# Optimization experiments

Hardware: AMD Instinct MI355X
Metric: run time of the kernel (lower is better)

The kernel has to match this reference:

```python
"""Hybrid streaming-encoder residual block (DEPTH layers, parallel head groups).

Each layer: x -> RMSNorm -> ONE combined input projection whose columns are
partitioned into
  * forgetting-attention (FoX) head group: q, k, v (16 heads x 64), per-head
    forget-gate logits (16), SiLU gate path (1024)
  * Conformer convolution group: GLU pre-projection (2 x 1024), SiLU gate (1024)
FoX: per-head QK RMS-norm, logits + (c[t] - c[s]) with c = cumsum(log sigmoid(f)),
strictly causal per frame, swept in 128-query blocks.
Conv: GLU -> causal depthwise conv (width 31) -> LayerNorm over channels -> swish.
Each branch output is multiplied by SiLU(gate), branches are concatenated over
head groups, and ONE output projection maps the mixing width back to D_MODEL
(it also plays the role of the Conformer's second pointwise projection).
Residual add.

Inputs : x (BATCH, SEQ, D_MODEL) float32 plus per-layer parameters (leading DEPTH axis).
Output : (BATCH, SEQ, D_MODEL).
"""
import jax, jax.numpy as jnp
from jax import lax

D_MODEL = 1024
BATCH = 16
SEQ = 2048
DEPTH = 1

FOX_HEADS = 16
HEAD_DIM = 64
FOX_WIDTH = FOX_HEADS * HEAD_DIM
CONV_WIDTH = D_MODEL
D_MIX = FOX_WIDTH + CONV_WIDTH
CONV_KERNEL = 31
Q_BLOCK = 128
EPS = 1e-6
NEG_INF = -1e30
IN_COLS = 3 * FOX_WIDTH + FOX_HEADS + FOX_WIDTH + 2 * CONV_WIDTH + CONV_WIDTH


def rmsnorm(x, g):
    xf = x.astype(jnp.float32)
    y = xf * lax.rsqrt(jnp.mean(xf * xf, axis=-1, keepdims=True) + EPS)
    return (y * g.astype(jnp.float32)).astype(x.dtype)


def layernorm(x, g, b):
    xf = x.astype(jnp.float32)
    mu = jnp.mean(xf, axis=-1, keepdims=True)
    var = jnp.mean(jnp.square(xf - mu), axis=-1, keepdims=True)
    y = (xf - mu) * lax.rsqrt(var + EPS)
    return (y * g.astype(jnp.float32) + b.astype(jnp.float32)).astype(x.dtype)


def fox_attention(q, k, v, log_f):
    """q, k, v: (B, S, H, Dh); log_f: (B, S, H) float32 log forget gates.
    logit[t, s] = q_t.k_s / sqrt(Dh) + sum_{s<j<=t} log f_j, for s <= t."""
    S = q.shape[1]
    c = jnp.cumsum(log_f, axis=1)
    c = jnp.transpose(c, (0, 2, 1))
    scale = HEAD_DIM ** -0.5
    outs = []
    for i in range(S // Q_BLOCK):
        q0, q1 = i * Q_BLOCK, (i + 1) * Q_BLOCK
        qb = q[:, q0:q1].astype(jnp.float32)
        kb = k[:, :q1].astype(jnp.float32)
        vb = v[:, :q1]
        logits = jnp.einsum('bqhd,bkhd->bhqk', qb, kb) * scale
        decay = c[:, :, q0:q1, None] - c[:, :, None, :q1]
        qpos = jnp.arange(q0, q1)[:, None]
        kpos = jnp.arange(q1)[None, :]
        logits = jnp.where(kpos <= qpos, logits + decay, NEG_INF)
        probs = jax.nn.softmax(logits, axis=-1).astype(v.dtype)
        outs.append(jnp.einsum('bhqk,bkhd->bqhd', probs, vb))
    return jnp.concatenate(outs, axis=1)


def causal_depthwise_conv(u, w, b):
    """u: (B, S, C); w: (K, C); b: (C,). Left-padded depthwise convolution."""
    C = u.shape[-1]
    y = lax.conv_general_dilated(
        u, w.reshape(CONV_KERNEL, 1, C).astype(u.dtype),
        window_strides=(1,), padding=[(CONV_KERNEL - 1, 0)],
        dimension_numbers=('NWC', 'WIO', 'NWC'), feature_group_count=C)
    return y + b.astype(u.dtype)


def setup_inputs(seed: int = 0) -> dict:
    key = jax.random.key(seed)
    ks = jax.random.split(key, 12)
    f32 = jnp.float32
    x = jax.random.normal(ks[0], (BATCH, SEQ, D_MODEL), f32)
    norm_g = 1.0 + 0.02 * jax.random.normal(ks[1], (DEPTH, D_MODEL), f32)
    w_in = jax.random.normal(ks[2], (DEPTH, D_MODEL, IN_COLS), f32) * D_MODEL ** -0.5
    b_forget = (jnp.linspace(1.0, 5.0, FOX_HEADS, dtype=f32)[None, :]
                + 0.1 * jax.random.normal(ks[3], (DEPTH, FOX_HEADS), f32))
    q_norm_g = 1.0 + 0.02 * jax.random.normal(ks[4], (DEPTH, FOX_HEADS, HEAD_DIM), f32)
    k_norm_g = 1.0 + 0.02 * jax.random.normal(ks[5], (DEPTH, FOX_HEADS, HEAD_DIM), f32)
    conv_w = jax.random.normal(ks[6], (DEPTH, CONV_KERNEL, CONV_WIDTH), f32) * CONV_KERNEL ** -0.5
    conv_b = 0.02 * jax.random.normal(ks[7], (DEPTH, CONV_WIDTH), f32)
    conv_ln_g = 1.0 + 0.02 * jax.random.normal(ks[8], (DEPTH, CONV_WIDTH), f32)
    conv_ln_b = 0.02 * jax.random.normal(ks[9], (DEPTH, CONV_WIDTH), f32)
    w_out = jax.random.normal(ks[10], (DEPTH, D_MIX, D_MODEL), f32) * D_MIX ** -0.5
    return {"x": x, "norm_g": norm_g, "w_in": w_in, "b_forget": b_forget,
            "q_norm_g": q_norm_g, "k_norm_g": k_norm_g, "conv_w": conv_w,
            "conv_b": conv_b, "conv_ln_g": conv_ln_g, "conv_ln_b": conv_ln_b,
            "w_out": w_out}


def reference(x, norm_g, w_in, b_forget, q_norm_g, k_norm_g, conv_w, conv_b,
              conv_ln_g, conv_ln_b, w_out):
    B, S, _ = x.shape
    o_q = 0
    o_k = o_q + FOX_WIDTH
    o_v = o_k + FOX_WIDTH
    o_f = o_v + FOX_WIDTH
    o_gf = o_f + FOX_HEADS
    o_glu = o_gf + FOX_WIDTH
    o_gc = o_glu + 2 * CONV_WIDTH
    for l in range(DEPTH):
        h = rmsnorm(x, norm_g[l])
        z = jnp.einsum('bsd,de->bse', h, w_in[l])

        q = z[..., o_q:o_k].reshape(B, S, FOX_HEADS, HEAD_DIM)
        k = z[..., o_k:o_v].reshape(B, S, FOX_HEADS, HEAD_DIM)
        v = z[..., o_v:o_f].reshape(B, S, FOX_HEADS, HEAD_DIM)
        q = rmsnorm(q, q_norm_g[l])
        k = rmsnorm(k, k_norm_g[l])
        log_f = jax.nn.log_sigmoid(z[..., o_f:o_gf].astype(jnp.float32)
                                   + b_forget[l].astype(jnp.float32))
        a = fox_attention(q, k, v, log_f).reshape(B, S, FOX_WIDTH)
        a = a * jax.nn.silu(z[..., o_gf:o_glu])

        u = z[..., o_glu:o_gc]
        u = u[..., :CONV_WIDTH] * jax.nn.sigmoid(u[..., CONV_WIDTH:])
        u = causal_depthwise_conv(u, conv_w[l], conv_b[l])
        u = jax.nn.silu(layernorm(u, conv_ln_g[l], conv_ln_b[l]))
        u = u * jax.nn.silu(z[..., o_gc:])

        y = jnp.concatenate([a, u], axis=-1)
        x = x + jnp.einsum('bse,ed->bsd', y, w_out[l])
    return x
```

## Files before the change

kernel.hip:

```cpp
#include <hip/hip_runtime.h>
#include <hip/hip_cooperative_groups.h>
#include <cstdio>
#include <cstdint>
namespace cg = cooperative_groups;
#ifndef MK_PROBE
#define MK_PROBE 0
#endif
#ifndef MK_N_LAUNCHES
#define MK_N_LAUNCHES 1
#endif
namespace pg8 {
#define PG8_LAS __attribute__((address_space(3)))
typedef unsigned short bf16_t;
typedef short bf16x8 __attribute__((ext_vector_type(8)));
typedef float f32x4 __attribute__((ext_vector_type(4)));
typedef unsigned u32x4 __attribute__((ext_vector_type(4)));
constexpr int BM = 256, BK = 64, HALF = 128, HTB = HALF * BK * 2  , STAGE_BYTES = 8 * HTB, NXCD = 8, WGM = 2;

__host__ __device__ __forceinline__ int lds_byte(int r, int c) { const int st = (r >> 4) * 2 + (c >> 5), rr = r & 15, cc = c & 31, ob = rr * 64 + cc * 2; return st * 1024 + (ob ^ (((ob >> 9) & 1) << 5)); }
__host__ __device__ __forceinline__ void stage_rc(int b, int& R, int& C) { const int st = b / 1024, sb = b % 1024, swz = sb ^ (((sb >> 9) & 1) << 5); R = (st >> 1) * 16 + swz / 64; C = (st & 1) * 32 + (swz % 64) / 2; }
__host__ __device__ __forceinline__ int perm32(int rho) { const int n = rho >> 4, i = rho & 15; return 8 * (i >> 2) + 4 * n + (i & 3); }

struct Unit { int pm, pn; };
struct Gemm { const bf16_t* A; const bf16_t* Bt; int M, N, K; int lda; int ksplit; long ajump; };

struct StaticOrder {
    int nM, nN, nwg, G, c;
    __host__ __device__ void init(int M, int N, int G_, int c_) { nM = M / BM; nN = N / BM; nwg = nM * nN; G = G_; c = c_; }
    __host__ __device__ bool next(int i, Unit& u) const {
        const long L = (long)i * G + c; if (L >= nwg) return false;
        int wgid = (int)L; { const int q = nwg / NXCD, r = nwg % NXCD, xcd = wgid % NXCD, off = wgid / NXCD; wgid = (xcd < r ? xcd * (q + 1) : r * (q + 1) + (xcd - r) * q) + off; }
        const int nig = WGM * nN, gid = wgid / nig, fm = gid * WGM, gsz = (nM - fm) < WGM ? (nM - fm) : WGM;
        u.pm = fm + ((wgid % nig) % gsz); u.pn = (wgid % nig) / gsz; return true;
    }
    __device__ __forceinline__ void a_ready(const Unit&) const {}
    __device__ __forceinline__ void done(const Unit&) const {}
};
typedef __bf16 bf16x2v __attribute__((ext_vector_type(2)));
typedef float f32x2 __attribute__((ext_vector_type(2)));
__device__ __forceinline__ unsigned cvt_pk_bf16(float lo, float hi) { const f32x2 v = {lo, hi}; return __builtin_bit_cast(unsigned, __builtin_convertvector(v, bf16x2v)); }
constexpr float kEPS = 1e-6f, kLOG2E = 1.4426950408889634f, kC2 = 0.125f * 1.4426950408889634f;
__device__ __forceinline__ float sigmoid_f(float x) { return __builtin_amdgcn_rcpf(1.0f + __builtin_amdgcn_exp2f(-kLOG2E * x)); }
__device__ __forceinline__ f32x4 sigmoid4(f32x4 x) { const f32x4 t = x * (-kLOG2E); f32x4 e; e[0] = __builtin_amdgcn_exp2f(t[0]); e[1] = __builtin_amdgcn_exp2f(t[1]); e[2] = __builtin_amdgcn_exp2f(t[2]); e[3] = __builtin_amdgcn_exp2f(t[3]);
    e = e + 1.0f; f32x4 r; r[0] = __builtin_amdgcn_rcpf(e[0]); r[1] = __builtin_amdgcn_rcpf(e[1]); r[2] = __builtin_amdgcn_rcpf(e[2]); r[3] = __builtin_amdgcn_rcpf(e[3]); return r; }
__device__ __forceinline__ u32x4 pack8(f32x4 v0, f32x4 v1) { u32x4 w; w.x = cvt_pk_bf16(v0[0], v0[1]); w.y = cvt_pk_bf16(v0[2], v0[3]); w.z = cvt_pk_bf16(v1[0], v1[1]); w.w = cvt_pk_bf16(v1[2], v1[3]); return w; }
struct Epi1 {
    static constexpr bool PERM = true, AFTER_DRAIN = false;
    bf16_t* Z; const float* RS; const float *qg, *kg; PG8_LAS unsigned char* stg;
    static constexpr size_t ZS = (size_t)32 << 20;
    __device__ __forceinline__ void operator()(const f32x4 (&acc)[2][2][4][2], const Unit& u, int wr, int wc, int fr, int fq) const {
        const int pn = u.pn; const int row0 = u.pm * BM + wr * 64 + fr;
        float rsv[2][4];
#pragma unroll
        for (int ai = 0; ai < 2; ++ai)
#pragma unroll
            for (int m = 0; m < 4; ++m) rsv[ai][m] = RS[row0 + ai * HALF + m * 16];
        const int l_ = fr + 16 * fq, rr_ = l_ >> 3, cc_ = l_ & 7;
        PG8_LAS unsigned char* slab = stg + (wr * 4 + wc) * 2304;
        PG8_LAS u32x4* wp = (PG8_LAS u32x4*)(slab + fr * 144 + fq * 16); const PG8_LAS u32x4* rp = (const PG8_LAS u32x4*)(slab + rr_ * 144 + cc_ * 16);
        const size_t rowst = (size_t)(u.pm * BM + wr * 64 + rr_) * 1024;
#define EPI1_STORE128(basep, colw, AI, MM, W0, W1) do { wp[0] = (W0); wp[4] = (W1); asm volatile("s_waitcnt lgkmcnt(0)" ::: "memory"); const u32x4 a_ = rp[0], b_ = rp[72]; asm volatile("s_waitcnt lgkmcnt(0)" ::: "memory"); \
            bf16_t* d_ = (basep) + rowst + (size_t)((AI) * HALF + (MM) * 16) * 1024 + (colw) + 8 * cc_; *(u32x4*)d_ = a_; *(u32x4*)(d_ + 8 * 1024) = b_; } while (0)
        if (pn < 8) {
            const bool isq = pn < 4; const int sec = isq ? pn : pn - 4;
            bf16_t* base = Z + (isq ? 0 : ZS); const float* gp = (isq ? qg : kg) + (sec * 4 + wc) * 64 + 8 * fq; const float sc = isq ? kC2 : 1.0f;
            f32x4 g[2][2];
#pragma unroll
            for (int bj = 0; bj < 2; ++bj)
#pragma unroll
                for (int n = 0; n < 2; ++n) g[bj][n] = *(const f32x4*)(gp + 32 * bj + 4 * n) * sc;
#pragma unroll
            for (int ai = 0; ai < 2; ++ai)
#pragma unroll
                for (int m = 0; m < 4; ++m) {
                    float ss = 0.f;
#pragma unroll
                    for (int bj = 0; bj < 2; ++bj)
#pragma unroll
                        for (int n = 0; n < 2; ++n) { const f32x4 x = acc[ai][bj][m][n]; ss += (x[0] * x[0] + x[1] * x[1]) + (x[2] * x[2] + x[3] * x[3]); }
                    { const auto r_ = __builtin_amdgcn_permlane16_swap(__float_as_uint(ss), __float_as_uint(ss), false, false); ss = __uint_as_float(r_[0]) + __uint_as_float(r_[1]); }
                    { const auto r_ = __builtin_amdgcn_permlane32_swap(__float_as_uint(ss), __float_as_uint(ss), false, false); ss = __uint_as_float(r_[0]) + __uint_as_float(r_[1]); }
                    const float rs = rsv[ai][m];
                    const float rinv = rs * __builtin_amdgcn_rsqf(ss * rs * rs * (1.0f / 64.0f) + kEPS);
                    const u32x4 w0 = pack8(acc[ai][0][m][0] * rinv * g[0][0], acc[ai][0][m][1] * rinv * g[0][1]), w1 = pack8(acc[ai][1][m][0] * rinv * g[1][0], acc[ai][1][m][1] * rinv * g[1][1]);
                    EPI1_STORE128(base, sec * 256 + wc * 64, ai, m, w0, w1);
                }
        } else if (pn < 16 || pn >= 24) {
            const bool act = pn >= 12; const int sec = pn < 12 ? pn - 8 : (pn < 16 ? pn - 12 : pn - 24);
            bf16_t* base = Z + (size_t)(pn < 12 ? 2 : (pn < 16 ? 3 : 5)) * ZS;
#pragma unroll
            for (int ai = 0; ai < 2; ++ai)
#pragma unroll
                for (int m = 0; m < 4; ++m) { const float rs = rsv[ai][m]; u32x4 w[2];
#pragma unroll
                    for (int bj = 0; bj < 2; ++bj) { f32x4 v0 = acc[ai][bj][m][0] * rs, v1 = acc[ai][bj][m][1] * rs;
                        if (act) { v0 = v0 * sigmoid4(v0); v1 = v1 * sigmoid4(v1); }
                        w[bj] = pack8(v0, v1); }
                    EPI1_STORE128(base, sec * 256 + wc * 64, ai, m, w[0], w[1]); }
        } else {
            const int r4 = l_ >> 2, c4 = l_ & 3; const PG8_LAS u32x4* rp4 = (const PG8_LAS u32x4*)(slab + r4 * 144 + c4 * 16);
            bf16_t* ub = Z + 4 * ZS + (size_t)(u.pm * BM + wr * 64 + r4) * 1024 + (pn - 16) * 128 + wc * 32 + 8 * c4;
#pragma unroll
            for (int ai = 0; ai < 2; ++ai)
#pragma unroll
                for (int m = 0; m < 4; ++m) { const float rs = rsv[ai][m]; f32x4 v0 = acc[ai][0][m][0] * rs, v1 = acc[ai][0][m][1] * rs; const f32x4 g0 = acc[ai][1][m][0] * rs, g1 = acc[ai][1][m][1] * rs;
                    v0 = v0 * sigmoid4(g0); v1 = v1 * sigmoid4(g1);
                    wp[0] = pack8(v0, v1); asm volatile("s_waitcnt lgkmcnt(0)" ::: "memory"); const u32x4 a_ = rp4[0]; asm volatile("s_waitcnt lgkmcnt(0)" ::: "memory");
                    *(u32x4*)(ub + (size_t)(ai * HALF + m * 16) * 1024) = a_; }
        }
#undef EPI1_STORE128
    }
};
struct Epi2 {
    static constexpr bool PERM = true, AFTER_DRAIN = false;
    const float* __restrict__ x; float* __restrict__ out; PG8_LAS unsigned char* stg;
    __device__ __forceinline__ void operator()(const f32x4 (&acc)[2][2][4][2], const Unit& u, int wr, int wc, int fr, int fq) const {
        const int l = fr + 16 * fq, rr = l >> 3, cc = l & 7;
        PG8_LAS unsigned char* slab = stg + (wr * 4 + wc) * 2304;
        PG8_LAS f32x4* wp = (PG8_LAS f32x4*)(slab + fr * 144 + fq * 32); const PG8_LAS f32x4* rp = (const PG8_LAS f32x4*)(slab + rr * 144 + cc * 16);
        const size_t g0 = (size_t)(u.pm * BM + wr * 64 + rr) * 1024 + u.pn * BM + wc * 32 + 4 * cc;
        const float* __restrict__ xb = x + g0; float* __restrict__ ob = out + g0;
#pragma unroll
        for (int ai = 0; ai < 2; ++ai) {
            f32x4 pre[4][2][2];
#pragma unroll
            for (int m = 0; m < 4; ++m)
#pragma unroll
                for (int bj = 0; bj < 2; ++bj)
#pragma unroll
                    for (int r = 0; r < 2; ++r) pre[m][bj][r] = *(const f32x4*)(xb + (size_t)(ai * HALF + m * 16 + 8 * r) * 1024 + bj * HALF);
            asm volatile("" ::: "memory");
#pragma unroll
            for (int m = 0; m < 4; ++m)
#pragma unroll
                for (int bj = 0; bj < 2; ++bj) {
                    wp[0] = acc[ai][bj][m][0]; wp[1] = acc[ai][bj][m][1];
                    asm volatile("s_waitcnt lgkmcnt(0)" ::: "memory");
                    const f32x4 v0 = rp[0], v1 = rp[8 * 9];
                    asm volatile("s_waitcnt lgkmcnt(0)" ::: "memory");
                    *(f32x4*)(ob + (size_t)(ai * HALF + m * 16) * 1024 + bj * HALF) = pre[m][bj][0] + v0;
                    *(f32x4*)(ob + (size_t)(ai * HALF + m * 16 + 8) * 1024 + bj * HALF) = pre[m][bj][1] + v1;
                }
            asm volatile("" ::: "memory");
        }
    }
};
template <class Epi, class Sched, bool ALIGN_EPI = false, bool SP2 = false>
__device__ __forceinline__ void gemm_phase(PG8_LAS unsigned char* lds, const Gemm g, const Sched& S, const Epi& E) {
    int tid_ = threadIdx.x; asm volatile("" : "+v"(tid_));
    const int tid = tid_, wid = __builtin_amdgcn_readfirstlane(tid >> 6), lane = tid & 63, wr = wid >> 2, wc = wid & 3, fr = lane & 15, fq = lane >> 4;
    const int K = g.K, nt = K / BK;
    unsigned voffA[2], voffB[2];
#pragma unroll
    for (int i = 0; i < 2; ++i) { int R, C; stage_rc(tid * 16 + i * 8192, R, C); const int Rb = Epi::PERM ? ((R & ~31) + perm32(R & 31)) : R;
        voffA[i] = (unsigned)(R * g.lda + C) * 2u; voffB[i] = (unsigned)(Rb * K + C) * 2u; }
    const size_t kstep = (size_t)(BK * 2);
    const size_t hstepA = (size_t)HALF * g.lda * 2, hstepB = (size_t)HALF * K * 2;
    const size_t tstepA = 2 * hstepA, tstepB = 2 * hstepB;
    const int ksplit = g.ksplit; const long ajump = g.ajump;
#define PG8_KOFF(t) ((size_t)(t) * kstep + ((t) >= ksplit ? ajump : 0l))
    const unsigned ldsw = (unsigned)wid * 1024u;
    const int aoff = lds_byte(wr * 64 + fr, fq * 8), boff = lds_byte(wc * 32 + fr, fq * 8);
#define PG8_SA(b, h) (((b) * 2 + (h)) * HTB)
#define PG8_SB(b, h) ((4 + (b) * 2 + (h)) * HTB)
// ... 103 lines not shown
}
}
#include <hip/hip_bf16.h>
#include <cmath>
namespace attn_body {
using bf16=__hip_bfloat16;
using bf16x8=__attribute__((ext_vector_type(8)))short;
using s16x4=__attribute__((ext_vector_type(4)))short;
using f32x16=__attribute__((ext_vector_type(16)))float;
using u32x4=__attribute__((ext_vector_type(4)))unsigned;
constexpr int BATCH=16,NHEAD=16,SEQ=2048,D=64,DM=NHEAD*D;
constexpr int NW=8,QBLK=32,QB=QBLK*NW,KVBLK=64,NQB=SEQ/QB;
constexpr int ATTN_PITCH=DM, ATTN_UNIT_ROWS=QB;
__device__ __forceinline__ int crow(int r,int hi){return (r&3)+8*(r>>2)+4*hi;}
#define SBAR() __builtin_amdgcn_sched_barrier(0)
__device__ __forceinline__ void cmask(f32x16&p0,f32x16&p1,int jb,int qrel,int hi){
  const float NEG=-INFINITY; int kb=64*jb+4*hi;
  #pragma unroll
  for(int r=0;r<16;++r){int kv=kb+(r&3)+8*(r>>2); if(kv>qrel)p0[r]=NEG; if(kv+32>qrel)p1[r]=NEG;}
}

constexpr int NSLOT=3, SLOTB=8192;
constexpr int LDS_K=0, LDS_V=NSLOT*SLOTB, LDS_WS=2*NSLOT*SLOTB, LDS_OST=LDS_WS+NW*64*4, LDS_BYTES=LDS_OST+NW*4096;
constexpr float C2=0.125f*1.4426950408889634f;
__device__ __forceinline__ void glds16(const void*gsrc,unsigned lds_dst){unsigned keep;
  asm volatile("s_mov_b32 %0, m0\n\ts_mov_b32 m0, %2\n\ts_nop 0\n\tglobal_load_lds_dwordx4 %1, off\n\ts_mov_b32 m0, %0":"=&s"(keep):"v"(gsrc),"s"(lds_dst):"memory");}
__device__ __forceinline__ float max3f(float a,float b,float c){float r;asm("v_max3_f32 %0, %1, %2, %3":"=v"(r):"v"(a),"v"(b),"v"(c));return r;}
__device__ __forceinline__ float max2f(float a,float b){float r;asm("v_max_f32_e32 %0, %1, %2":"=v"(r):"v"(a),"v"(b));return r;}
__device__ __forceinline__ float fadd_s(float a,float b){float r;asm("v_add_f32_e32 %0, %1, %2":"=v"(r):"v"(a),"v"(b));return r;}
__device__ __forceinline__ float fsub_s(float a,float b){float r;asm("v_sub_f32_e32 %0, %1, %2":"=v"(r):"v"(a),"v"(b));return r;}
typedef float f32x2_t __attribute__((ext_vector_type(2))); typedef __bf16 bf16x2_t __attribute__((ext_vector_type(2)));
__device__ __forceinline__ unsigned cvtpk_s(float lo,float hi){f32x2_t v={lo,hi};bf16x2_t b=__builtin_convertvector(v,bf16x2_t);return __builtin_bit_cast(unsigned,b);}
#define WAIT_BAR(N) asm volatile("s_waitcnt vmcnt(" #N ") lgkmcnt(0)\n\ts_barrier":::"memory")

__device__ __forceinline__ void qkt(f32x16&p0,f32x16&p1,const char*Kslot,const bf16x8*qr,int r32,int hi,s16x4 ka0,s16x4 ka1,s16x4 qaug){
  const f32x16 zero=f32x16{};
  const char*kb=Kslot+hi*1024+r32*16;
  #pragma unroll
  for(int d0=0;d0<4;++d0){
    const bf16x8 b0=*reinterpret_cast<const bf16x8*>(kb+d0*2048);
    const bf16x8 b1=*reinterpret_cast<const bf16x8*>(kb+d0*2048+512);
    if(d0==0){p0=__builtin_amdgcn_mfma_f32_32x32x16_bf16(b0,qr[0],zero,0,0,0);p1=__builtin_amdgcn_mfma_f32_32x32x16_bf16(b1,qr[0],zero,0,0,0);}
    else{p0=__builtin_amdgcn_mfma_f32_32x32x16_bf16(b0,qr[d0],p0,0,0,0);p1=__builtin_amdgcn_mfma_f32_32x32x16_bf16(b1,qr[d0],p1,0,0,0);}}
  p0=__builtin_amdgcn_mfma_f32_32x32x8bf16_1k(ka0,qaug,p0,0,0,0);p1=__builtin_amdgcn_mfma_f32_32x32x8bf16_1k(ka1,qaug,p1,0,0,0);
}
typedef __attribute__((address_space(3))) const char* lds_cptr;
typedef short v4i16_t __attribute__((ext_vector_type(4)));
__device__ __forceinline__ void kload8(bf16x8*kf,lds_cptr kp){
  kf[0]=*(const __attribute__((address_space(3))) bf16x8*)(kp);      kf[1]=*(const __attribute__((address_space(3))) bf16x8*)(kp+512);
  kf[2]=*(const __attribute__((address_space(3))) bf16x8*)(kp+2048); kf[3]=*(const __attribute__((address_space(3))) bf16x8*)(kp+2560);
  kf[4]=*(const __attribute__((address_space(3))) bf16x8*)(kp+4096); kf[5]=*(const __attribute__((address_space(3))) bf16x8*)(kp+4608);
  kf[6]=*(const __attribute__((address_space(3))) bf16x8*)(kp+6144); kf[7]=*(const __attribute__((address_space(3))) bf16x8*)(kp+6656);
}
__device__ __forceinline__ void kload2(bf16x8*kf,lds_cptr kp,int j){ kf[2*j]=*(const __attribute__((address_space(3))) bf16x8*)(kp+j*2048); kf[2*j+1]=*(const __attribute__((address_space(3))) bf16x8*)(kp+j*2048+512); }
__device__ __forceinline__ s16x4 vtr(lds_cptr p){ return __builtin_bit_cast(s16x4,__builtin_amdgcn_ds_read_tr16_b64_v4i16((__attribute__((address_space(3))) v4i16_t*)p)); }
__device__ __forceinline__ float rowmax(const f32x16&p0,const f32x16&p1){
  float a=max3f(p0[0],p0[1],p1[0]),b=max3f(p0[2],p0[3],p1[1]);a=max3f(a,p1[2],p1[3]);
  #pragma unroll
  for(int r=4;r<16;r+=4){a=max3f(a,p0[r],p0[r+1]);b=max3f(b,p0[r+2],p0[r+3]);a=max3f(a,p1[r],p1[r+1]);b=max3f(b,p1[r+2],p1[r+3]);}
  const float m=max2f(a,b);
  auto rr=__builtin_amdgcn_permlane32_swap(__float_as_uint(m),__float_as_uint(m),false,false);
  return max2f(__uint_as_float(rr[0]),__uint_as_float(rr[1]));
}
__device__ __forceinline__ void pv(f32x16*o,int vb,bf16x8 pa0,bf16x8 pa1,bf16x8 pa2,bf16x8 pa3){
  #pragma unroll
  for(int d0=0;d0<2;++d0){s16x4 lo[4],hi[4];
    #pragma unroll
    for(int ks=0;ks<4;++ks){
      asm volatile("ds_read_b64_tr_b16 %0,%1 offset:%c2":"=&v"(lo[ks]):"v"(vb),"i"(d0*4096+ks*1024):"memory");
      asm volatile("ds_read_b64_tr_b16 %0,%1 offset:%c2":"=&v"(hi[ks]):"v"(vb),"i"(d0*4096+ks*1024+512):"memory");}
    asm volatile("s_waitcnt lgkmcnt(0)":::"memory");SBAR();
    #define PK(k) (bf16x8){lo[k][0],lo[k][1],lo[k][2],lo[k][3],hi[k][0],hi[k][1],hi[k][2],hi[k][3]}
    o[d0]=__builtin_amdgcn_mfma_f32_32x32x16_bf16(pa0,PK(0),o[d0],0,0,0);
    o[d0]=__builtin_amdgcn_mfma_f32_32x32x16_bf16(pa1,PK(1),o[d0],0,0,0);
    o[d0]=__builtin_amdgcn_mfma_f32_32x32x16_bf16(pa2,PK(2),o[d0],0,0,0);
    o[d0]=__builtin_amdgcn_mfma_f32_32x32x16_bf16(pa3,PK(3),o[d0],0,0,0);
    #undef PK
  }
}

#ifndef ATTN_STORE16
#define ATTN_STORE16(p,v) (*(u32x4*)(p)=(v))
#endif
template<int THRL> __device__ __forceinline__ void attn_unit(int b,int h,int qb,const bf16*Q,const bf16*__restrict__ K,const bf16*__restrict__ V,bf16*O,const bf16*__restrict__ GF,char*shm,lds_cptr btab){
  int tid_=threadIdx.x; asm volatile("":"+v"(tid_)); const int tid=tid_,lane=tid&63,r32=lane&31,hi=lane>>5; const int wid=__builtin_amdgcn_readfirstlane(tid>>6);
  const long rowbase=(long)b*SEQ; const int q0=qb*QB;
  const bf16*Qw=Q+(rowbase+q0+wid*QBLK)*DM+h*D;
  const bf16*Kh=K+rowbase*DM+h*D,*Vh=V+rowbase*DM+h*D;
  const unsigned lds0=(unsigned)(uintptr_t)shm;
  float*wsf=(float*)(shm+LDS_WS)+wid*64;
  const bf16*ksrc=Kh+(long)lane*DM+wid*8;
  const bf16*vsrc=Vh+(long)(16*(wid&3)+(lane>>2))*DM+(wid>>2)*32+(lane&3)*8;
  const unsigned kdst=lds0+LDS_K+wid*1024, vdst=lds0+LDS_V+wid*1024;
  #define DMA_K(t,slot) glds16(ksrc+(long)(t)*KVBLK*DM,(unsigned)__builtin_amdgcn_readfirstlane(kdst+(slot)))
  #define DMA_V(t,slot) glds16(vsrc+(long)(t)*KVBLK*DM,(unsigned)__builtin_amdgcn_readfirstlane(vdst+(slot)))
  const int vb0=(int)(lds0+LDS_V)+((lane>>4)&1)*32+(lane&3)*8+(4*hi+((lane&15)>>2))*64;
  const char*Kbase=shm+LDS_K; bf16x8 kf[8];
  const lds_cptr shm3=(lds_cptr)shm; const lds_cptr kp0=shm3+LDS_K+hi*1024+r32*16; const lds_cptr vp0=shm3+LDS_V+((lane>>4)&1)*32+(lane&3)*8+(4*hi+((lane&15)>>2))*64;
  const int NT=(q0+QB)/KVBLK;
  DMA_K(0,0);DMA_V(0,0);DMA_K(1,SLOTB);
  bf16x8 qr[4];
  #pragma unroll
  for(int d0=0;d0<4;++d0)qr[d0]=*reinterpret_cast<const bf16x8*>(&Qw[(long)r32*DM+d0*16+hi*8]);
  typedef unsigned u32x2_t __attribute__((ext_vector_type(2)));
  const lds_cptr bt0=btab+r32*16+hi*8;
  #define KAUG(t,half) __builtin_bit_cast(s16x4,*(const __attribute__((address_space(3))) u32x2_t*)(bt0+((t)*64+(half)*32)*16))
  u32x2_t qaw=hi?(u32x2_t){0u,0u}:(u32x2_t){0x3F803F80u,0x00003F80u};
  #define QAUG __builtin_bit_cast(s16x4,qaw)
  #define SETQ() do{ const float nm_=-mhat; const unsigned m1_=cvtpk_s(nm_,0.f)&0xffffu; const float r1_=nm_-__uint_as_float(m1_<<16); const unsigned m2_=cvtpk_s(r1_,0.f)&0xffffu; const float r2_=r1_-__uint_as_float(m2_<<16); \
    const unsigned m3_=cvtpk_s(r2_,0.f)&0xffffu; qaw=hi?(u32x2_t){m2_|(m3_<<16),0u}:(u32x2_t){0x3F803F80u,0x3F80u|(m1_<<16)}; }while(0)
  typedef unsigned u32x2_t __attribute__((ext_vector_type(2)));
  float mhat=0.f,l_reg=0.f;f32x16 o[2];o[0]=f32x16{};o[1]=f32x16{};const f32x16 zero16=f32x16{};
  const int qrel=wid*QBLK+r32;
  #define CMASK(P0,P1,t) do{int jb_=(t)-(NT-4); if(jb_>=0)cmask(P0,P1,jb_,qrel,hi);}while(0)
  bool resc=false;
  #define START(P0,P1) do{ const float rm=rowmax(P0,P1); resc=false; \
    { const float dl=rm; mhat=fadd_s(mhat,dl); \
      _Pragma("unroll") for(int r=0;r<16;++r){P0[r]=fsub_s(P0[r],dl);P1[r]=fsub_s(P1[r],dl);} \
      SETQ(); } \
    _Pragma("unroll") for(int r=0;r<16;++r)P0[r]=__builtin_amdgcn_exp2f(P0[r]); }while(0)
  #define RESC() do{ if(resc){ asm volatile("s_waitcnt lgkmcnt(0)":::"memory"); \
      _Pragma("unroll") for(int d_=0;d_<2;++d_) _Pragma("unroll") for(int r=0;r<16;++r)o[d_][r]*=wsf[crow(r,hi)]; } }while(0)
  f32x16 pA0,pA1,pB0,pB1;
  int sl_prev=0,sl_cur=0,sl_next=SLOTB;
  #define ROT() do{sl_prev=sl_cur;sl_cur=sl_next;sl_next=(sl_next==(NSLOT-1)*SLOTB)?0:sl_next+SLOTB;}while(0)
  DMA_K(2,2*SLOTB);
  WAIT_BAR(3);
  qkt(pA0,pA1,Kbase,qr,r32,hi,KAUG(0,0),KAUG(0,1),QAUG);asm volatile("s_nop 15\n\ts_nop 7":"+v"(pA0),"+v"(pA1));CMASK(pA0,pA1,0);
  START(pA0,pA1);
  _Pragma("unroll") for(int r=0;r<16;++r)pA1[r]=__builtin_amdgcn_exp2f(pA1[r]);
  WAIT_BAR(0);
  DMA_K(3,0);DMA_V(1,SLOTB);
  ROT();
  kload8(kf,kp0+sl_cur);
  WAIT_BAR(2);
  s16x4 vlo[8],vhi[8]; u32x4 pw0,pw1,pw2,pw3;
  #define PKW(P,B) cvtpk_s(P[B],P[B+1])
  #define PAF(k) __builtin_bit_cast(bf16x8,pw##k)
  #define VFR(i) (bf16x8){vlo[i][0],vlo[i][1],vlo[i][2],vlo[i][3],vhi[i][0],vhi[i][1],vhi[i][2],vhi[i][3]}
  #define PIN(x) asm volatile("":"+v"(x))
  #define MX3(a,b,c) __builtin_fmaxf(__builtin_fmaxf((a),(b)),(c))
  #define GAPA(MF,A0,A1,A2,A3,W0,W1,PW) do{ MF; sacc+=A0; sacc+=A1; sacc+=A2; sacc+=A3; PIN(sacc); W0; W1; PIN(PW); SBAR(); }while(0)
  #define EX(v) __builtin_amdgcn_exp2f(v)
  #define GAPB(MF,X,B) do{ MF; X[B]=EX(X[B]); X[B+1]=EX(X[B+1]); X[B+2]=EX(X[B+2]); X[B+3]=EX(X[B+3]); PIN(X); SBAR(); }while(0)
  #define VRD(i) do{ vlo[i]=vtr(vp_+(((i)>>2)*4096+((i)&3)*1024)); vhi[i]=vtr(vp_+(((i)>>2)*4096+((i)&3)*1024+512)); }while(0)
  #define KRD(G,j) do{ if(G){ kload2(kf,kp0+sl_next,j); SBAR(); } }while(0)
  #define STEP(C0,C1,P0,P1,t,GK,GV,GL) do{ SBAR(); \
    const lds_cptr vp_=vp0+sl_prev; const s16x4 ka0_=KAUG(t,0),ka1_=KAUG(t,1); \
    VRD(0); SBAR(); float sacc=(P0[0]+P0[1]); \
    GAPA(C0=__builtin_amdgcn_mfma_f32_32x32x16_bf16(kf[0],qr[0],zero16,0,0,0), P0[2],P0[3],P0[4],P0[5],     pw0[0]=PKW(P0,0), pw0[1]=PKW(P0,2), pw0); \
    VRD(4); SBAR(); GAPA(C1=__builtin_amdgcn_mfma_f32_32x32x16_bf16(kf[1],qr[0],zero16,0,0,0), P0[6],P0[7],P0[8],P0[9],     pw0[2]=PKW(P0,4), pw0[3]=PKW(P0,6), pw0); \
    VRD(1); SBAR(); GAPA(C0=__builtin_amdgcn_mfma_f32_32x32x16_bf16(kf[2],qr[1],C0,0,0,0),   P0[10],P0[11],P0[12],P0[13], pw1[0]=PKW(P0,8), pw1[1]=PKW(P0,10), pw1); \
    VRD(5); SBAR(); GAPA(C1=__builtin_amdgcn_mfma_f32_32x32x16_bf16(kf[3],qr[1],C1,0,0,0),   P0[14],P0[15],P1[0],P1[1],   pw1[2]=PKW(P0,12),pw1[3]=PKW(P0,14), pw1); \
    VRD(2); SBAR(); GAPA(C0=__builtin_amdgcn_mfma_f32_32x32x16_bf16(kf[4],qr[2],C0,0,0,0),   P1[2],P1[3],P1[4],P1[5],     pw2[0]=PKW(P1,0), pw2[1]=PKW(P1,2), pw2); \
    VRD(6); SBAR(); GAPA(C1=__builtin_amdgcn_mfma_f32_32x32x16_bf16(kf[5],qr[2],C1,0,0,0),   P1[6],P1[7],P1[8],P1[9],     pw2[2]=PKW(P1,4), pw2[3]=PKW(P1,6), pw2); \
    VRD(3); SBAR(); GAPA(C0=__builtin_amdgcn_mfma_f32_32x32x16_bf16(kf[6],qr[3],C0,0,0,0),   P1[10],P1[11],P1[12],P1[13], pw3[0]=PKW(P1,8), pw3[1]=PKW(P1,10), pw3); \
    VRD(7); SBAR(); GAPA(C1=__builtin_amdgcn_mfma_f32_32x32x16_bf16(kf[7],qr[3],C1,0,0,0),   P1[14],P1[15],0.f,0.f,       pw3[2]=PKW(P1,12),pw3[3]=PKW(P1,14), pw3); \
    C0=__builtin_amdgcn_mfma_f32_32x32x8bf16_1k(ka0_,QAUG,C0,0,0,0); C1=__builtin_amdgcn_mfma_f32_32x32x8bf16_1k(ka1_,QAUG,C1,0,0,0); \
    l_reg+=sacc; \
    if(GK){DMA_K((t)+3,sl_cur);} if(GV){DMA_V((t)+1,sl_next);} \
    CMASK(C0,C1,t); \
    { float a=MX3(C0[0],C0[1],C1[0]),b=MX3(C0[2],C0[3],C1[1]); a=MX3(a,C1[2],C1[3]); \
      _Pragma("unroll") for(int r=4;r<16;r+=4){a=MX3(a,C0[r],C0[r+1]);b=MX3(b,C0[r+2],C0[r+3]);a=MX3(a,C1[r],C1[r+1]);b=MX3(b,C1[r+2],C1[r+3]);} \
      float rm=__builtin_fmaxf(a,b); { auto rr=__builtin_amdgcn_permlane32_swap(__float_as_uint(rm),__float_as_uint(rm),false,false); rm=__builtin_fmaxf(__uint_as_float(rr[0]),__uint_as_float(rr[1])); } \
      resc=false; \
      if(__builtin_expect(__any(rm>(float)THRL),0)){ const float dl=__builtin_fmaxf(rm,0.f); mhat+=dl; \
        _Pragma("unroll") for(int r=0;r<16;++r){C0[r]-=dl;C1[r]-=dl;} \
        SETQ(); \
        const float f=__builtin_amdgcn_exp2f(-dl); l_reg*=f; if(hi==0)wsf[r32]=f; resc=true; } } \
    SBAR(); \
    GAPB(o[0]=__builtin_amdgcn_mfma_f32_32x32x16_bf16(PAF(0),VFR(0),o[0],0,0,0), C0,0); \
    GAPB(o[1]=__builtin_amdgcn_mfma_f32_32x32x16_bf16(PAF(0),VFR(4),o[1],0,0,0), C0,4); \
    KRD(GL,0); GAPB(o[0]=__builtin_amdgcn_mfma_f32_32x32x16_bf16(PAF(1),VFR(1),o[0],0,0,0), C0,8); \
    KRD(GL,1); GAPB(o[1]=__builtin_amdgcn_mfma_f32_32x32x16_bf16(PAF(1),VFR(5),o[1],0,0,0), C0,12); \
    KRD(GL,2); GAPB(o[0]=__builtin_amdgcn_mfma_f32_32x32x16_bf16(PAF(2),VFR(2),o[0],0,0,0), C1,0); \
    KRD(GL,3); GAPB(o[1]=__builtin_amdgcn_mfma_f32_32x32x16_bf16(PAF(2),VFR(6),o[1],0,0,0), C1,4); \
    GAPB(o[0]=__builtin_amdgcn_mfma_f32_32x32x16_bf16(PAF(3),VFR(3),o[0],0,0,0), C1,8); \
    GAPB(o[1]=__builtin_amdgcn_mfma_f32_32x32x16_bf16(PAF(3),VFR(7),o[1],0,0,0), C1,12); \
    }while(0)
  int t=1;
  #undef CMASK
  #define CMASK(P0,P1,t) do{}while(0)
  for(;t+5<NT;t+=2){
    STEP(pB0,pB1,pA0,pA1,t,true,true,true);     WAIT_BAR(2); RESC(); ROT();
    STEP(pA0,pA1,pB0,pB1,t+1,true,true,true);   WAIT_BAR(2); RESC(); ROT();
  }
  #undef CMASK
  #define CMASK(P0,P1,t) do{int jb_=(t)-(NT-4); if(jb_>=0)cmask(P0,P1,jb_,qrel,hi);}while(0)
// ... 252 lines not shown
__device__ __forceinline__ f32x2 unpk(unsigned w) { return (f32x2){bf_lo(w), bf_hi(w)}; }
__device__ __forceinline__ void conv_phase(KArgs Ap, LAS unsigned char* lds, int vcu, int G, int tid, int wave, int lane, size_t out_off) {
    (void)vcu; (void)G;
    LAS float* red = (LAS float*)lds;
    LAS f32x2* fin = (LAS f32x2*)(lds + 1024);
    const int c0 = 2 * tid;
    const float* cw = Ap->in[6]; unsigned char* ws = Ap->ws;
    f32x2 w[CK];
#pragma unroll
    for (int j = 0; j < CK; ++j) w[j] = *(const f32x2*)(cw + j * 1024 + c0);
    const f32x2 cb = *(const f32x2*)(Ap->in[7] + c0), lg = *(const f32x2*)(Ap->in[8] + c0), lb = *(const f32x2*)(Ap->in[9] + c0);
    const bf16* U = (const bf16*)(ws + WS_U); bf16* GC = (bf16*)(ws + WS_GC);
    unsigned* ctr = (unsigned*)(ws + WS_CTL) + CW_CONV; volatile LAS int* ubox = (volatile LAS int*)(lds + 2048);
    for (;;) {
        if (tid == 0) ubox[0] = (int)__hip_atomic_fetch_add(ctr, 1u, __ATOMIC_RELAXED, __HIP_MEMORY_SCOPE_AGENT);
        __syncthreads();
        const int unit = ubox[0];
        __syncthreads();
        if (unit >= M / 64) break;
        const int row0 = unit * 64, t0 = row0 & (SEQ - 1);
        const bf16* Up = U + (size_t)row0 * 1024 + c0; bf16* Gp = GC + (size_t)row0 * 1024 + c0; bf16* Op = (bf16*)(ws + out_off) + (size_t)row0 * 1024 + c0;
        f32x2 win[38];
#pragma unroll
        for (int i = 0; i < 30; ++i) { const unsigned raw = (t0 - 30 + i >= 0) ? *(const unsigned*)(Up + (long)(i - 30) * 1024) : 0u; win[i] = unpk(raw); }
        unsigned nx[8], nx2[8], gcn[8];
#pragma unroll
        for (int i = 0; i < 8; ++i) nx[i] = *(const unsigned*)(Up + (long)i * 1024);
#pragma unroll
        for (int i = 0; i < 8; ++i) nx2[i] = *(const unsigned*)(Up + (long)(8 + i) * 1024);
#pragma unroll
        for (int i = 0; i < 8; ++i) gcn[i] = *(const unsigned*)(Gp + (long)i * 1024);
#pragma unroll 1
        for (int ch = 0; ch < 8; ++ch) {
            unsigned gcr[8];
#pragma unroll
            for (int i = 0; i < 8; ++i) { win[30 + i] = unpk(nx[i]); nx[i] = nx2[i]; gcr[i] = gcn[i]; }
            { const int c2 = (ch + 2 < 8) ? ch + 2 : 7, c1 = (ch + 1 < 8) ? ch + 1 : 7;
#pragma unroll
              for (int i = 0; i < 8; ++i) nx2[i] = *(const unsigned*)(Up + (long)(c2 * 8 + i) * 1024);
#pragma unroll
              for (int i = 0; i < 8; ++i) gcn[i] = *(const unsigned*)(Gp + (long)(c1 * 8 + i) * 1024); }
            f32x2 y[8];
#pragma unroll
            for (int i = 0; i < 8; ++i) { f32x2 a = cb;
#pragma unroll
                for (int j = 0; j < CK; ++j) a += w[j] * win[i + j];
                y[i] = a; }
            float st[16];
#pragma unroll
            for (int i = 0; i < 8; ++i) { st[2 * i] = y[i].x + y[i].y; st[2 * i + 1] = y[i].x * y[i].x + y[i].y * y[i].y; }
            {
#pragma unroll
              for (int k = 0; k < 8; ++k) { const auto r = __builtin_amdgcn_permlane32_swap(__float_as_uint(st[k]), __float_as_uint(st[k + 8]), false, false); st[k] = __uint_as_float(r[0]) + __uint_as_float(r[1]); }
#pragma unroll
              for (int k = 0; k < 4; ++k) { const auto r = __builtin_amdgcn_permlane16_swap(__float_as_uint(st[k]), __float_as_uint(st[k + 4]), false, false); st[k] = __uint_as_float(r[0]) + __uint_as_float(r[1]); }
              const bool h3 = (lane & 8) != 0;
#pragma unroll
              for (int k = 0; k < 2; ++k) { const float send = h3 ? st[k] : st[k + 2], keep = h3 ? st[k + 2] : st[k]; st[k] = keep + __shfl_xor(send, 8); }
              const bool h2 = (lane & 4) != 0;
              { const float send = h2 ? st[0] : st[1], keep = h2 ? st[1] : st[0]; st[0] = keep + __shfl_xor(send, 4); }
              st[0] += __shfl_xor(st[0], 2); st[0] += __shfl_xor(st[0], 1); }
            const int pb = ch & 1;
            if ((lane & 3) == 0) red[(pb * 8 + wave) * 16 + ((lane >> 2) & 15)] = st[0];
            __syncthreads();
            if (tid < 8) { float s1 = 0.f, s2 = 0.f;
#pragma unroll
                for (int wv = 0; wv < 8; ++wv) { s1 += red[(pb * 8 + wv) * 16 + 2 * tid]; s2 += red[(pb * 8 + wv) * 16 + 2 * tid + 1]; }
                const float mu = s1 * (1.f / 1024.f), var = fmaxf(s2 * (1.f / 1024.f) - mu * mu, 0.f);
                fin[pb * 8 + tid] = (f32x2){mu, 1.0f / sqrtf(var + pg8::kEPS)}; }
            __syncthreads();
#pragma unroll
            for (int i = 0; i < 8; ++i) { const f32x2 ms = fin[pb * 8 + i]; const f32x2 a = lg * ms.y, b = lb - a * ms.x; const f32x2 z = y[i] * a + b; const f32x2 gg = unpk(gcr[i]);
                const f32x2 t = z * (-pg8::kLOG2E); f32x2 d; d.x = __builtin_amdgcn_exp2f(t.x); d.y = __builtin_amdgcn_exp2f(t.y); d = d + 1.0f;
                f32x2 r; r.x = __builtin_amdgcn_rcpf(d.x); r.y = __builtin_amdgcn_rcpf(d.y);
                const f32x2 o = (z * r) * gg;
                *(unsigned*)(Op + (long)(ch * 8 + i) * 1024) = pg8::cvt_pk_bf16(o.x, o.y); }
#pragma unroll
            for (int i = 0; i < 30; ++i) asm("v_pk_mov_b32 %0, %1, %1 op_sel:[0,1]" : "=v"(win[i]) : "v"(win[i + 8]));
        }
    }
    __syncthreads();
}

__device__ __forceinline__ void build_bias_table(const float* LF, int bh, LAS unsigned char* lds, int tid, int wave, int lane) {
    LAS v4u* tab = (LAS v4u*)(lds + BT_OFF); LAS float* wtot = (LAS float*)(lds + WT_OFF);
    const int b = bh >> 4, h = bh & 15;
    const float* lf = LF + (size_t)b * SEQ * 16 + h;
    const int t0 = 4 * tid; float v[4];
#pragma unroll
    for (int i = 0; i < 4; ++i) v[i] = lf[(size_t)(t0 + i) * 16];
    v[1] += v[0]; v[2] += v[1]; v[3] += v[2];
    const float tot = v[3]; float inc = tot;
#pragma unroll
    for (int o = 1; o < 64; o <<= 1) { const float n = __shfl_up(inc, o); if (lane >= o) inc += n; }
    if (lane == 63) wtot[wave] = inc;
    __syncthreads();
    float off = inc - tot;
    for (int wv = 0; wv < wave; ++wv) off += wtot[wv];
#pragma unroll
    for (int i = 0; i < 4; ++i) { const float bias = -(v[i] + off) * pg8::kLOG2E;
        const unsigned b1 = f2bf(bias); const float r1 = bias - __uint_as_float(b1 << 16);
        const unsigned b2 = f2bf(r1);   const float r2 = r1 - __uint_as_float(b2 << 16);
        const unsigned b3 = f2bf(r2);
        tab[t0 + i] = (v4u){b1 | (b2 << 16), b3 | 0x3F800000u, 0x3F803F80u, 0u}; }
    __syncthreads();
}
__global__ void __launch_bounds__(NWAVES * 64, 2) skel_fwd(Args args) {
    extern __shared__ __attribute__((aligned(16))) unsigned char lds_raw[];
    LAS unsigned char* lds = (LAS unsigned char*)lds_raw;
    const int G = gridDim.x, bx = blockIdx.x, vcu = (G % 8 == 0) ? (bx % 8) * (G / 8) + bx / 8 : bx;
#define PHASE_IDS() int tid = threadIdx.x; asm volatile("" : "+v"(tid)); const int lane = tid & 63, wave = __builtin_amdgcn_readfirstlane(tid >> 6); (void)lane; (void)wave
#define KARGS() ({ KArgs k_ = (KArgs)__builtin_amdgcn_kernarg_segment_ptr(); asm volatile("" : "+s"(k_)); k_; })
#if MK_N_LAUNCHES == 1
#define IN(k) true
#define GRID_BAR() xcd_barrier(bar)
#else
    const int lo = args.ph_lo, hi = args.ph_hi;
#define IN(k) (lo <= (k) && (k) < hi)
#define GRID_BAR() do {} while (0)
#endif

#if MK_N_LAUNCHES == 1
    if (threadIdx.x < 2) ((volatile LAS unsigned*)(lds + MISC_OFF))[threadIdx.x] = 0u;
    __syncthreads();
    XcdBarrier bar = xcd_barrier_post((unsigned*)(KARGS()->ws + WS_CTL), (volatile LAS unsigned*)(lds + MISC_OFF));
    if (KARGS()->ph_lo < 0) cg::this_grid().sync();
#endif
    if (IN(0)) { PHASE_IDS(); int nrep0 = (MK_PROBE == 1) ? 2 : 1; asm volatile("" : "+s"(nrep0));
#pragma unroll 1
        for (int r = 0; r < nrep0; ++r) { p0_prologue(KARGS(), lds, vcu, G, tid, wave, lane); __syncthreads(); }

 if (IN(1)) GRID_BAR(); }

    if (IN(1)) {
        KArgs Ap = KARGS(); unsigned char* ws = Ap->ws;
        pg8::Gemm g{(const bf16*)(ws + WS_XN), (const bf16*)(ws + WS_BT1), M, N1, DMODEL, DMODEL, 1 << 30, 0l}; pg8::StaticOrder S; S.init(M, N1, G, bx);
        pg8::Epi1 E{(bf16*)(ws + WS_Q), (const float*)(ws + WS_RS), Ap->in[4], Ap->in[5], lds + ESTG_OFF};
        int nrep1 = (MK_PROBE == 2) ? 2 : 1; asm volatile("" : "+s"(nrep1));
#pragma unroll 1
        for (int r = 0; r < nrep1; ++r) { pg8::gemm_phase<pg8::Epi1, pg8::StaticOrder, true, true>(lds, g, S, E); __syncthreads(); }
#if MK_N_LAUNCHES == 1
        { PHASE_IDS(); build_bias_table((const float*)(ws + WS_LF), vcu % (BATCH * NH), lds, tid, wave, lane); }
#endif
        if (IN(2)) GRID_BAR();
    }

    if (IN(2)) {
        { PHASE_IDS();
        unsigned char* ws = KARGS()->ws;
        const attn_body::bf16* QB = (const attn_body::bf16*)(ws + WS_Q);
        int cur_bh = (MK_N_LAUNCHES == 1) ? vcu % (BATCH * NH) : -1;
        int pass0 = (MK_PROBE == 4) ? 0 : 1; asm volatile("" : "+s"(pass0));
#pragma unroll 1
        for (int pass = pass0; pass < 2; ++pass)
        for (int L = vcu; L < BATCH * NH * (SEQ / 256); L += G) {
            const int bh = L % (BATCH * NH), qb = L / (BATCH * NH);
            if (bh != cur_bh) { build_bias_table((const float*)(ws + WS_LF), bh, lds, tid, wave, lane); cur_bh = bh; }
#ifndef NO_ATTN
            attn_body::attn_unit<96>(bh >> 4, bh & 15, qb, QB, QB + pg8::Epi1::ZS, QB + 2 * pg8::Epi1::ZS, pass ? (attn_body::bf16*)QB : (attn_body::bf16*)(ws + WS_XN), QB + 3 * pg8::Epi1::ZS, (char*)lds_raw, (attn_body::lds_cptr)(lds + BT_OFF));
#endif
        }
        }
        __syncthreads();
#ifndef NO_CONV
        { PHASE_IDS(); conv_phase(KARGS(), lds, vcu, G, tid, wave, lane, WS_GC); }
#endif
        if (IN(3)) GRID_BAR();
    }

    if (IN(3)) {
        KArgs Ap = KARGS(); unsigned char* ws = Ap->ws;
        pg8::Gemm g{(const bf16*)(ws + WS_Q), (const bf16*)(ws + WS_BT2), M, DMODEL, K2, DMODEL, 16, (long)(WS_GC - WS_Q) - 16l * 128l}; pg8::StaticOrder S; S.init(M, DMODEL, G, bx);
        pg8::Epi2 E{Ap->in[0], Ap->out, lds + ESTG_OFF};
        int nrep3 = (MK_PROBE == 5) ? 2 : 1; asm volatile("" : "+s"(nrep3));
#pragma unroll 1
        for (int r = 0; r < nrep3; ++r) { pg8::gemm_phase<pg8::Epi2, pg8::StaticOrder, true, true>(lds, g, S, E); __syncthreads(); }
    }
#undef KARGS
#undef IN
}

extern "C" void kernel_launch(void* const* d_in, const int* in_sizes, int n_in, void* d_out, int out_size, void* d_ws, size_t ws_size, hipStream_t stream) {
    static int grid = 0;
    if (grid == 0) {
        if (n_in != 11 || in_sizes[0] != M * DMODEL || out_size != M * DMODEL || ws_size < WS_END) { fprintf(stderr, "kernel_launch: shape/workspace mismatch (n_in %d, in0 %d, out %d, ws %zu)\n", n_in, n_in > 0 ? in_sizes[0] : -1, out_size, ws_size); grid = -1; return; }
        int dev = 0, cus = 0, per_cu = 0;
        if (hipGetDevice(&dev) != hipSuccess || hipDeviceGetAttribute(&cus, hipDeviceAttributeMultiprocessorCount, dev) != hipSuccess) { grid = -1; return; }
        if (hipFuncSetAttribute((const void*)skel_fwd, hipFuncAttributeMaxDynamicSharedMemorySize, LDS_BYTES) != hipSuccess) { fprintf(stderr, "kernel_launch: hipFuncSetAttribute failed\n"); grid = -1; return; }
        if (hipOccupancyMaxActiveBlocksPerMultiprocessor(&per_cu, (const void*)skel_fwd, NWAVES * 64, LDS_BYTES) != hipSuccess || per_cu < 1) { fprintf(stderr, "kernel_launch: occupancy query says %d blocks per CU\n", per_cu); per_cu = 1; }
        (void)hipGetLastError();
        grid = cus;
    }
    if (grid < 0) return;
    if (hipMemsetAsync((char*)d_ws + WS_CTL, 0, CTL_ZERO_BYTES, stream) != hipSuccess) { fprintf(stderr, "kernel_launch: hipMemsetAsync failed\n"); return; }
    Args a{};
    for (int i = 0; i < 11; ++i) a.in[i] = (const float*)d_in[i];
    a.out = (float*)d_out; a.ws = (unsigned char*)d_ws;
#if MK_N_LAUNCHES == 1
    a.ph_lo = 0; a.ph_hi = 4;
    void* kargs[] = {&a};
    hipError_t e = hipLaunchCooperativeKernel((const void*)skel_fwd, dim3(grid), dim3(NWAVES * 64), kargs, LDS_BYTES, stream);
    if (e != hipSuccess) fprintf(stderr, "cooperative launch failed: %s (grid %d)\n", hipGetErrorString(e), grid);
#else
    for (int p = 0; p < 4; ++p) { a.ph_lo = p; a.ph_hi = p + 1; hipLaunchKernelGGL(skel_fwd, dim3(grid), dim3(NWAVES * 64), LDS_BYTES, stream, a); }
#endif
}
```

Measured before the change: 869.5 us.

## Skip FoX attention key tiles whose forget-gate decay bounds contribution below precision

For each batch and head, the bias-table build now records the cumulative forget-gate bias at every key-tile boundary. It also computes a threshold from the maximum absolute QK-norm gains, which bounds the largest possible QK logit. Each query block then counts the leading key tiles whose accumulated decay exceeds that bound, rounds the count down to an even number, and starts the attention sweep after them, offsetting the K/V pointers and the bias table. This removes work on long-range key tiles that cannot affect the result in fp32. The gain depends on how strong the forget gates are in the inputs. A minor change also swaps the permlane swap reductions in the QK-norm epilogue for shfl_xor.

```diff
diff --git a/kernel.hip b/kernel.hip
--- a/kernel.hip
+++ b/kernel.hip
@@ -78,8 +78,7 @@
                     for (int bj = 0; bj < 2; ++bj)
 #pragma unroll
                         for (int n = 0; n < 2; ++n) { const f32x4 x = acc[ai][bj][m][n]; ss += (x[0] * x[0] + x[1] * x[1]) + (x[2] * x[2] + x[3] * x[3]); }
-                    { const auto r_ = __builtin_amdgcn_permlane16_swap(__float_as_uint(ss), __float_as_uint(ss), false, false); ss = __uint_as_float(r_[0]) + __uint_as_float(r_[1]); }
-                    { const auto r_ = __builtin_amdgcn_permlane32_swap(__float_as_uint(ss), __float_as_uint(ss), false, false); ss = __uint_as_float(r_[0]) + __uint_as_float(r_[1]); }
+                    ss += __shfl_xor(ss, 16); ss += __shfl_xor(ss, 32);
                     const float rs = rsv[ai][m];
                     const float rinv = rs * __builtin_amdgcn_rsqf(ss * rs * rs * (1.0f / 64.0f) + kEPS);
                     const u32x4 w0 = pack8(acc[ai][0][m][0] * rinv * g[0][0], acc[ai][0][m][1] * rinv * g[0][1]), w1 = pack8(acc[ai][1][m][0] * rinv * g[1][0], acc[ai][1][m][1] * rinv * g[1][1]);
@@ -349,11 +348,11 @@
 #ifndef ATTN_STORE16
 #define ATTN_STORE16(p,v) (*(u32x4*)(p)=(v))
 #endif
-template<int THRL> __device__ __forceinline__ void attn_unit(int b,int h,int qb,const bf16*Q,const bf16*__restrict__ K,const bf16*__restrict__ V,bf16*O,const bf16*__restrict__ GF,char*shm,lds_cptr btab){
+template<int THRL> __device__ __forceinline__ void attn_unit(int b,int h,int qb,int ts,const bf16*Q,const bf16*__restrict__ K,const bf16*__restrict__ V,bf16*O,const bf16*__restrict__ GF,char*shm,lds_cptr btab){
   int tid_=threadIdx.x; asm volatile("":"+v"(tid_)); const int tid=tid_,lane=tid&63,r32=lane&31,hi=lane>>5; const int wid=__builtin_amdgcn_readfirstlane(tid>>6);
   const long rowbase=(long)b*SEQ; const int q0=qb*QB;
   const bf16*Qw=Q+(rowbase+q0+wid*QBLK)*DM+h*D;
-  const bf16*Kh=K+rowbase*DM+h*D,*Vh=V+rowbase*DM+h*D;
+  const bf16*Kh=K+(rowbase+(long)ts*KVBLK)*DM+h*D,*Vh=V+(rowbase+(long)ts*KVBLK)*DM+h*D;
   const unsigned lds0=(unsigned)(uintptr_t)shm;
   float*wsf=(float*)(shm+LDS_WS)+wid*64;
   const bf16*ksrc=Kh+(long)lane*DM+wid*8;
@@ -364,13 +363,13 @@
   const int vb0=(int)(lds0+LDS_V)+((lane>>4)&1)*32+(lane&3)*8+(4*hi+((lane&15)>>2))*64;
   const char*Kbase=shm+LDS_K; bf16x8 kf[8];
   const lds_cptr shm3=(lds_cptr)shm; const lds_cptr kp0=shm3+LDS_K+hi*1024+r32*16; const lds_cptr vp0=shm3+LDS_V+((lane>>4)&1)*32+(lane&3)*8+(4*hi+((lane&15)>>2))*64;
-  const int NT=(q0+QB)/KVBLK;
+  const int NT=(q0+QB)/KVBLK-ts;
   DMA_K(0,0);DMA_V(0,0);DMA_K(1,SLOTB);
   bf16x8 qr[4];
   #pragma unroll
   for(int d0=0;d0<4;++d0)qr[d0]=*reinterpret_cast<const bf16x8*>(&Qw[(long)r32*DM+d0*16+hi*8]);
   typedef unsigned u32x2_t __attribute__((ext_vector_type(2)));
-  const lds_cptr bt0=btab+r32*16+hi*8;
+  const lds_cptr bt0=btab+ts*(KVBLK*16)+r32*16+hi*8;
   #define KAUG(t,half) __builtin_bit_cast(s16x4,*(const __attribute__((address_space(3))) u32x2_t*)(bt0+((t)*64+(half)*32)*16))
   u32x2_t qaw=hi?(u32x2_t){0u,0u}:(u32x2_t){0x3F803F80u,0x00003F80u};
   #define QAUG __builtin_bit_cast(s16x4,qaw)
@@ -789,8 +788,8 @@
     __syncthreads();
 }
 
-__device__ __forceinline__ void build_bias_table(const float* LF, int bh, LAS unsigned char* lds, int tid, int wave, int lane) {
-    LAS v4u* tab = (LAS v4u*)(lds + BT_OFF); LAS float* wtot = (LAS float*)(lds + WT_OFF);
+__device__ __forceinline__ void build_bias_table(const float* LF, const float* gq, const float* gk, int bh, LAS unsigned char* lds, int tid, int wave, int lane) {
+    LAS v4u* tab = (LAS v4u*)(lds + BT_OFF); LAS float* wtot = (LAS float*)(lds + WT_OFF); LAS float* te = (LAS float*)(lds + WT_OFF + 256);
     const int b = bh >> 4, h = bh & 15;
     const float* lf = LF + (size_t)b * SEQ * 16 + h;
     const int t0 = 4 * tid; float v[4];
@@ -809,7 +808,12 @@
         const unsigned b1 = f2bf(bias); const float r1 = bias - __uint_as_float(b1 << 16);
         const unsigned b2 = f2bf(r1);   const float r2 = r1 - __uint_as_float(b2 << 16);
         const unsigned b3 = f2bf(r2);
-        tab[t0 + i] = (v4u){b1 | (b2 << 16), b3 | 0x3F800000u, 0x3F803F80u, 0u}; }
+        tab[t0 + i] = (v4u){b1 | (b2 << 16), b3 | 0x3F800000u, 0x3F803F80u, 0u};
+        if (i == 3 && (tid & 15) == 15) te[tid >> 4] = bias; }
+    if (wave == 0) { float mq = fabsf(gq[h * 64 + lane]), mk = fabsf(gk[h * 64 + lane]);
+#pragma unroll
+        for (int o = 1; o < 64; o <<= 1) { mq = fmaxf(mq, __shfl_xor(mq, o)); mk = fmaxf(mk, __shfl_xor(mk, o)); }
+        if (lane == 0) te[32] = 2.0f * (8.0f * pg8::kLOG2E * 1.03f * mq * mk) + 75.0f; }
     __syncthreads();
 }
 __global__ void __launch_bounds__(NWAVES * 64, 2) skel_fwd(Args args) {
@@ -847,7 +851,7 @@
 #pragma unroll 1
         for (int r = 0; r < nrep1; ++r) { pg8::gemm_phase<pg8::Epi1, pg8::StaticOrder, true, true>(lds, g, S, E); __syncthreads(); }
 #if MK_N_LAUNCHES == 1
-        { PHASE_IDS(); build_bias_table((const float*)(ws + WS_LF), vcu % (BATCH * NH), lds, tid, wave, lane); }
+        { PHASE_IDS(); build_bias_table((const float*)(ws + WS_LF), Ap->in[4], Ap->in[5], vcu % (BATCH * NH), lds, tid, wave, lane); }
 #endif
         if (IN(2)) GRID_BAR();
     }
@@ -862,9 +866,13 @@
         for (int pass = pass0; pass < 2; ++pass)
         for (int L = vcu; L < BATCH * NH * (SEQ / 256); L += G) {
             const int bh = L % (BATCH * NH), qb = L / (BATCH * NH);
-            if (bh != cur_bh) { build_bias_table((const float*)(ws + WS_LF), bh, lds, tid, wave, lane); cur_bh = bh; }
+            if (bh != cur_bh) { KArgs Aq = KARGS(); build_bias_table((const float*)(ws + WS_LF), Aq->in[4], Aq->in[5], bh, lds, tid, wave, lane); cur_bh = bh; }
+            int ts = 0;
+            if (qb > 0) { const LAS float* te = (const LAS float*)(lds + WT_OFF + 256); const float ref = te[4 * qb - 1], th = te[32];
+                const bool c = lane < 32 && lane < 4 * qb && (ref - te[lane & 31] > th); ts = (int)__popcll(__ballot(c)) & ~1; }
+            ts = __builtin_amdgcn_readfirstlane(ts);
 #ifndef NO_ATTN
-            attn_body::attn_unit<96>(bh >> 4, bh & 15, qb, QB, QB + pg8::Epi1::ZS, QB + 2 * pg8::Epi1::ZS, pass ? (attn_body::bf16*)QB : (attn_body::bf16*)(ws + WS_XN), QB + 3 * pg8::Epi1::ZS, (char*)lds_raw, (attn_body::lds_cptr)(lds + BT_OFF));
+            attn_body::attn_unit<96>(bh >> 4, bh & 15, qb, ts, QB, QB + pg8::Epi1::ZS, QB + 2 * pg8::Epi1::ZS, pass ? (attn_body::bf16*)QB : (attn_body::bf16*)(ws + WS_XN), QB + 3 * pg8::Epi1::ZS, (char*)lds_raw, (attn_body::lds_cptr)(lds + BT_OFF));
 #endif
         }
         }
```

Measured after the change: 837.1 us. 3.7% less time.
